# Performance work log

Measured on AMD Instinct MI355X. Metric: run time of the kernel, lower is better.

Reference implementation:

```python
"""Two interleaved layers of a hybrid diffusion / flow-matching backbone over latent tokens.

Layer 0: grouped-query attention (QK-norm, 2-D axial rotary over the latent grid).
Layer 1: multi-head latent attention (low-rank compressed KV, decoupled 2-D axial rotary key, QK-norm).
Each layer is one adaLN-modulated pre-RMSNorm sub-layer whose branch is widened Mamba-block style
(the input projection also yields a SiLU gate path multiplying the branch output before the output projection).
Context tokens form an un-noised prefix through the same weights, modulated by c_ctx, and read only context;
latent tokens read all context keys plus all latent keys in one softmax.

Inputs:  x (BATCH, SEQ, D_MODEL), c (BATCH, D_MODEL), ctx (BATCH, CTX_LEN, D_MODEL), c_ctx (D_MODEL,), layer params.
Output:  latent stream (BATCH, SEQ, D_MODEL).
"""
import jax, jax.numpy as jnp
from jax import lax

D_MODEL = 1024
BATCH = 2
SEQ = 8192
DEPTH = 2

CTX_LEN = 256
GRID_W = 64
Q_BLOCK = 128
ROPE_THETA = 10000.0
NORM_EPS = 1e-6

GQA_HEADS = 16
GQA_KV_HEADS = 4
GQA_GROUP = GQA_HEADS // GQA_KV_HEADS
GQA_HEAD_DIM = 64
GQA_WIDTH = GQA_HEADS * GQA_HEAD_DIM
GQA_KV_WIDTH = GQA_KV_HEADS * GQA_HEAD_DIM
GQA_IN_COLS = 2 * GQA_KV_WIDTH + 2 * GQA_WIDTH
GQA_CTX_COLS = 2 * GQA_KV_WIDTH

MLA_HEADS = 16
MLA_NOPE = 64
MLA_ROPE = 32
MLA_V = 64
MLA_Q_LORA = 384
MLA_KV_LORA = 256
MLA_WIDTH = MLA_HEADS * MLA_V
MLA_CTX_COLS = MLA_KV_LORA + MLA_ROPE
MLA_IN_COLS = MLA_CTX_COLS + MLA_Q_LORA + MLA_WIDTH


def rms_norm(x, w):
    xf = x.astype(jnp.float32)
    y = xf * lax.rsqrt(jnp.mean(xf * xf, axis=-1, keepdims=True) + NORM_EPS)
    return (y * w.astype(jnp.float32)).astype(x.dtype)


def adaln_params(cond, w_mod, b_mod):
    mod = jax.nn.silu(cond) @ w_mod + b_mod
    return jnp.split(mod, 3, axis=-1)


def axial_rope_tables(n_tokens, rot_dim, dtype):
    """cos/sin of shape (n_tokens, rot_dim): first half row index, second half column index."""
    rows = n_tokens // GRID_W
    row = jnp.repeat(jnp.arange(rows, dtype=jnp.float32), GRID_W)
    col = jnp.tile(jnp.arange(GRID_W, dtype=jnp.float32), rows)
    axis_dim = rot_dim // 2
    inv_freq = jnp.power(ROPE_THETA, -jnp.arange(0, axis_dim, 2, dtype=jnp.float32) / axis_dim)
    ang_r = row[:, None] * inv_freq[None, :]
    ang_c = col[:, None] * inv_freq[None, :]
    ang = jnp.concatenate([ang_r, ang_r, ang_c, ang_c], axis=-1)
    return jnp.cos(ang).astype(dtype), jnp.sin(ang).astype(dtype)


def apply_axial_rope(x, cos, sin):
    """x: (B, S, ..., rot_dim); rotate-half applied separately within row and column halves."""
    shape = (1, cos.shape[0]) + (1,) * (x.ndim - 3) + (cos.shape[-1],)
    cos = cos.reshape(shape)
    sin = sin.reshape(shape)
    x1, x2, x3, x4 = jnp.split(x, 4, axis=-1)
    rotated = jnp.concatenate([-x2, x1, -x4, x3], axis=-1)
    return x * cos + rotated * sin


def sweep_query_blocks(fn, *q_arrays):
    """Apply fn to consecutive Q_BLOCK-query blocks of (B, S, ...) arrays; returns (B, S, ...)."""
    B, S = q_arrays[0].shape[:2]
    nb = S // Q_BLOCK
    blocks = tuple(jnp.moveaxis(a.reshape((B, nb, Q_BLOCK) + a.shape[2:]), 1, 0) for a in q_arrays)
    out = lax.map(lambda blk: fn(*blk), blocks)
    out = jnp.moveaxis(out, 0, 1)
    return out.reshape((B, S) + out.shape[3:])


def gqa_attend(q, k, v):
    s = jnp.einsum('bqhgd,bkhd->bhgqk', q, k).astype(jnp.float32) * (GQA_HEAD_DIM ** -0.5)
    p = jax.nn.softmax(s, axis=-1).astype(v.dtype)
    return jnp.einsum('bhgqk,bkhd->bqhgd', p, v)


def mla_attend(q_nope, q_rope, k_nope, k_rope, v):
    s = (jnp.einsum('bqhd,bkhd->bhqk', q_nope, k_nope)
         + jnp.einsum('bqhr,bkr->bhqk', q_rope, k_rope)).astype(jnp.float32) * ((MLA_NOPE + MLA_ROPE) ** -0.5)
    p = jax.nn.softmax(s, axis=-1).astype(v.dtype)
    return jnp.einsum('bhqk,bkhd->bqhd', p, v)


def gqa_mixer(h, hc, p, cos, sin, with_ctx_out):
    B, S, _ = h.shape
    L = hc.shape[1]
    cuts = [GQA_KV_WIDTH, 2 * GQA_KV_WIDTH, 2 * GQA_KV_WIDTH + GQA_WIDTH]
    k, v, q, g = jnp.split(h @ p["w_in"], cuts, axis=-1)
    q = apply_axial_rope(rms_norm(q.reshape(B, S, GQA_KV_HEADS, GQA_GROUP, GQA_HEAD_DIM), p["q_norm"]), cos, sin)
    k = apply_axial_rope(rms_norm(k.reshape(B, S, GQA_KV_HEADS, GQA_HEAD_DIM), p["k_norm"]), cos, sin)
    v = v.reshape(B, S, GQA_KV_HEADS, GQA_HEAD_DIM)
    w_ctx = p["w_in"] if with_ctx_out else p["w_in"][:, :GQA_CTX_COLS]
    proj_c = hc @ w_ctx
    kc = rms_norm(proj_c[..., :GQA_KV_WIDTH].reshape(B, L, GQA_KV_HEADS, GQA_HEAD_DIM), p["k_norm"])
    vc = proj_c[..., GQA_KV_WIDTH:GQA_CTX_COLS].reshape(B, L, GQA_KV_HEADS, GQA_HEAD_DIM)
    k_all = jnp.concatenate([kc, k], axis=1)
    v_all = jnp.concatenate([vc, v], axis=1)
    o = sweep_query_blocks(lambda qb: gqa_attend(qb, k_all, v_all), q).reshape(B, S, GQA_WIDTH)
    y = (o * jax.nn.silu(g)) @ p["w_out"]
    yc = None
    if with_ctx_out:
        qc = rms_norm(proj_c[..., GQA_CTX_COLS:GQA_CTX_COLS + GQA_WIDTH]
                      .reshape(B, L, GQA_KV_HEADS, GQA_GROUP, GQA_HEAD_DIM), p["q_norm"])
        gc = proj_c[..., GQA_CTX_COLS + GQA_WIDTH:]
        oc = gqa_attend(qc, kc, vc).reshape(B, L, GQA_WIDTH)
        yc = (oc * jax.nn.silu(gc)) @ p["w_out"]
    return y, yc


def mla_mixer(h, hc, p, cos, sin, with_ctx_out):
    B, S, _ = h.shape
    L = hc.shape[1]

    def kv_heads(kv_a, k_r, n):
        kv = (rms_norm(kv_a, p["kv_a_norm"]) @ p["w_kv_b"]).reshape(B, n, MLA_HEADS, MLA_NOPE + MLA_V)
        k_nope, v = jnp.split(kv, [MLA_NOPE], axis=-1)
        return rms_norm(k_nope, p["k_nope_norm"]), rms_norm(k_r, p["k_rope_norm"]), v

    def q_heads(q_a, n):
        q = (rms_norm(q_a, p["q_a_norm"]) @ p["w_q_b"]).reshape(B, n, MLA_HEADS, MLA_NOPE + MLA_ROPE)
        q = rms_norm(q, p["q_norm"])
        return jnp.split(q, [MLA_NOPE], axis=-1)

    cuts = [MLA_KV_LORA, MLA_CTX_COLS, MLA_CTX_COLS + MLA_Q_LORA]
    kv_a, k_r, q_a, g = jnp.split(h @ p["w_in"], cuts, axis=-1)
    k_nope, k_rope, v = kv_heads(kv_a, k_r, S)
    k_rope = apply_axial_rope(k_rope, cos, sin)
    q_nope, q_rope = q_heads(q_a, S)
    q_rope = apply_axial_rope(q_rope, cos, sin)
    w_ctx = p["w_in"] if with_ctx_out else p["w_in"][:, :MLA_CTX_COLS]
    proj_c = hc @ w_ctx
    kc_nope, kc_rope, vc = kv_heads(proj_c[..., :MLA_KV_LORA], proj_c[..., MLA_KV_LORA:MLA_CTX_COLS], L)
    kn_all = jnp.concatenate([kc_nope, k_nope], axis=1)
    kr_all = jnp.concatenate([kc_rope, k_rope], axis=1)
    v_all = jnp.concatenate([vc, v], axis=1)
    o = sweep_query_blocks(lambda qn, qr: mla_attend(qn, qr, kn_all, kr_all, v_all), q_nope, q_rope)
    y = (o.reshape(B, S, MLA_WIDTH) * jax.nn.silu(g)) @ p["w_out"]
    yc = None
    if with_ctx_out:
        qc_nope, qc_rope = q_heads(proj_c[..., MLA_CTX_COLS:MLA_CTX_COLS + MLA_Q_LORA], L)
        gc = proj_c[..., MLA_CTX_COLS + MLA_Q_LORA:]
        oc = mla_attend(qc_nope, qc_rope, kc_nope, kc_rope, vc).reshape(B, L, MLA_WIDTH)
        yc = (oc * jax.nn.silu(gc)) @ p["w_out"]
    return y, yc


def hybrid_layer(x, ctx, c, c_ctx, w_mod, b_mod, norm_w, mixer, mixer_params, cos, sin, with_ctx_out):
    shift, scale, gate = adaln_params(c, w_mod, b_mod)
    shift_c, scale_c, gate_c = adaln_params(c_ctx, w_mod, b_mod)
    h = rms_norm(x, norm_w) * (1.0 + scale[:, None, :]) + shift[:, None, :]
    hc = rms_norm(ctx, norm_w) * (1.0 + scale_c) + shift_c
    y, yc = mixer(h, hc, mixer_params, cos, sin, with_ctx_out)
    x = x + gate[:, None, :] * y
    if with_ctx_out:
        ctx = ctx + gate_c * yc
    return x, ctx


def _normal(key, shape, scale):
    return jax.random.normal(key, shape, dtype=jnp.float32) * scale


def _gain(key, n):
    return 1.0 + 0.01 * jax.random.normal(key, (n,), dtype=jnp.float32)


def setup_inputs(seed: int = 0) -> dict:
    key = jax.random.key(seed)
    ks = jax.random.split(key, 24)
    D = D_MODEL
    return {
        "x": _normal(ks[0], (BATCH, SEQ, D), 1.0),
        "c": _normal(ks[1], (BATCH, D), 1.0),
        "ctx": _normal(ks[2], (BATCH, CTX_LEN, D), 1.0),
        "c_ctx": _normal(ks[3], (D,), 1.0),
        "l0_w_mod": _normal(ks[4], (D, 3 * D), 0.5 * D ** -0.5),
        "l0_b_mod": _normal(ks[5], (3 * D,), 0.01),
        "l0_norm": _gain(ks[6], D),
        "l0_w_in": _normal(ks[7], (D, GQA_IN_COLS), D ** -0.5),
        "l0_q_norm": _gain(ks[8], GQA_HEAD_DIM),
        "l0_k_norm": _gain(ks[9], GQA_HEAD_DIM),
        "l0_w_out": _normal(ks[10], (GQA_WIDTH, D), GQA_WIDTH ** -0.5),
        "l1_w_mod": _normal(ks[11], (D, 3 * D), 0.5 * D ** -0.5),
        "l1_b_mod": _normal(ks[12], (3 * D,), 0.01),
        "l1_norm": _gain(ks[13], D),
        "l1_w_in": _normal(ks[14], (D, MLA_IN_COLS), D ** -0.5),
        "l1_kv_a_norm": _gain(ks[15], MLA_KV_LORA),
        "l1_w_kv_b": _normal(ks[16], (MLA_KV_LORA, MLA_HEADS * (MLA_NOPE + MLA_V)), MLA_KV_LORA ** -0.5),
        "l1_q_a_norm": _gain(ks[17], MLA_Q_LORA),
        "l1_w_q_b": _normal(ks[18], (MLA_Q_LORA, MLA_HEADS * (MLA_NOPE + MLA_ROPE)), MLA_Q_LORA ** -0.5),
        "l1_q_norm": _gain(ks[19], MLA_NOPE + MLA_ROPE),
        "l1_k_nope_norm": _gain(ks[20], MLA_NOPE),
        "l1_k_rope_norm": _gain(ks[21], MLA_ROPE),
        "l1_w_out": _normal(ks[22], (MLA_WIDTH, D), MLA_WIDTH ** -0.5),
    }


def reference(x, c, ctx, c_ctx,
              l0_w_mod, l0_b_mod, l0_norm, l0_w_in, l0_q_norm, l0_k_norm, l0_w_out,
              l1_w_mod, l1_b_mod, l1_norm, l1_w_in, l1_kv_a_norm, l1_w_kv_b, l1_q_a_norm, l1_w_q_b,
              l1_q_norm, l1_k_nope_norm, l1_k_rope_norm, l1_w_out):
    n_tokens = x.shape[1]
    cos_a, sin_a = axial_rope_tables(n_tokens, GQA_HEAD_DIM, x.dtype)
    cos_b, sin_b = axial_rope_tables(n_tokens, MLA_ROPE, x.dtype)
    gqa_params = {"w_in": l0_w_in, "q_norm": l0_q_norm, "k_norm": l0_k_norm, "w_out": l0_w_out}
    mla_params = {"w_in": l1_w_in, "kv_a_norm": l1_kv_a_norm, "w_kv_b": l1_w_kv_b,
                  "q_a_norm": l1_q_a_norm, "w_q_b": l1_w_q_b, "q_norm": l1_q_norm,
                  "k_nope_norm": l1_k_nope_norm, "k_rope_norm": l1_k_rope_norm, "w_out": l1_w_out}
    layers = [
        (l0_w_mod, l0_b_mod, l0_norm, gqa_mixer, gqa_params, cos_a, sin_a),
        (l1_w_mod, l1_b_mod, l1_norm, mla_mixer, mla_params, cos_b, sin_b),
    ]
    for i in range(DEPTH):
        w_mod, b_mod, norm_w, mixer, params, cos, sin = layers[i]
        x, ctx = hybrid_layer(x, ctx, c, c_ctx, w_mod, b_mod, norm_w, mixer, params, cos, sin,
                              with_ctx_out=(i < DEPTH - 1))
    return x
```

## Files before the change

### kernel.hip

```cpp
#include <hip/hip_runtime.h>
#include <hip/hip_bf16.h>
#include <cstdio>
#include <cstdint>

#define DEVI __device__ __forceinline__
#define LAS __attribute__((address_space(3)))
#define GAS __attribute__((address_space(1)))

constexpr int NB = 2, SEQ = 8192, DM = 1024, CTXL = 256, TK = SEQ + CTXL;
constexpr int ML = NB * SEQ, MC = NB * CTXL, MT = ML + MC;
constexpr int GRIDW = 64;
constexpr float EPS = 1e-6f;
constexpr float LOG2E = 1.4426950408889634f;
constexpr int N_IN0 = 2560, N_IN1 = 1696, N_IN1P = 1792;
constexpr float C2_GQA = 0.125f * LOG2E;
constexpr float C2_MLA = 0.10206207261596575f * LOG2E;

typedef unsigned short bf16_t;
typedef short bf16x8 __attribute__((ext_vector_type(8)));
typedef short s16x4 __attribute__((ext_vector_type(4)));
typedef float f32x4 __attribute__((ext_vector_type(4)));
typedef float f32x2 __attribute__((ext_vector_type(2)));
typedef float f32x16 __attribute__((ext_vector_type(16)));
typedef unsigned u32x4 __attribute__((ext_vector_type(4)));
typedef unsigned u32x2 __attribute__((ext_vector_type(2)));

DEVI float bf2f(bf16_t v) { return __uint_as_float((unsigned)v << 16); }
DEVI unsigned f2bf(float f) { unsigned u = __float_as_uint(f); return (u + 0x7fffu + ((u >> 16) & 1u)) >> 16; }
DEVI unsigned pk2(float lo, float hi) { return f2bf(lo) | (f2bf(hi) << 16); }
DEVI float wave_sum(float v) {
#pragma unroll
    for (int o = 1; o < 64; o <<= 1) v += __shfl_xor(v, o);
    return v;
}
DEVI float silu_f(float v) { return v / (1.f + __expf(-v)); }
namespace pg8 {
#define PG8_LAS __attribute__((address_space(3)))
typedef unsigned short bf16_t;
typedef short bf16x8 __attribute__((ext_vector_type(8)));
typedef float f32x4 __attribute__((ext_vector_type(4)));
typedef unsigned u32x4 __attribute__((ext_vector_type(4)));
constexpr int BM = 256, BK = 64, HALF = 128, HTB = HALF * BK * 2  , STAGE_BYTES = 8 * HTB, NXCD = 8, WGM = 8;

__host__ __device__ __forceinline__ int lds_byte(int r, int c) { const int st = (r >> 4) * 2 + (c >> 5), rr = r & 15, cc = c & 31, ob = rr * 64 + cc * 2; return st * 1024 + (ob ^ (((ob >> 9) & 1) << 5)); }
__host__ __device__ __forceinline__ void stage_rc(int b, int& R, int& C) { const int st = b / 1024, sb = b % 1024, swz = sb ^ (((sb >> 9) & 1) << 5); R = (st >> 1) * 16 + swz / 64; C = (st & 1) * 32 + (swz % 64) / 2; }
__host__ __device__ __forceinline__ int perm32(int rho) { const int n = rho >> 4, i = rho & 15; return 8 * (i >> 2) + 4 * n + (i & 3); }

struct Unit { int pm, pn; };
struct Gemm { const bf16_t* A; const bf16_t* Bt; int M, N, K; };

struct StaticOrder {
    int nM, nN, nwg, G, c;
    __host__ __device__ void init(int M, int N, int G_, int c_) { nM = M / BM; nN = N / BM; nwg = nM * nN; G = G_; c = c_; }
    __host__ __device__ bool next(int i, Unit& u) const {
        const long L = (long)i * G + c; if (L >= nwg) return false;
        int wgid = (int)L; { const int q = nwg / NXCD, r = nwg % NXCD, xcd = wgid % NXCD, off = wgid / NXCD; wgid = (xcd < r ? xcd * (q + 1) : r * (q + 1) + (xcd - r) * q) + off; }
        const int nig = WGM * nN, gid = wgid / nig, fm = gid * WGM, gsz = (nM - fm) < WGM ? (nM - fm) : WGM;
        u.pm = fm + ((wgid % nig) % gsz); u.pn = (wgid % nig) / gsz; return true;
    }
    __device__ __forceinline__ void a_ready(const Unit&) const {}
    __device__ __forceinline__ void done(const Unit&) const {}
};


struct ROrder {
    int pm0, nM, nN, nwg, G, c;
    __host__ __device__ void init(int pm0_, int npm, int N, int G_, int c_) { pm0 = pm0_; nM = npm; nN = N / BM; nwg = nM * nN; G = G_; c = c_; }
    __host__ __device__ bool next(int i, Unit& u) const {
        const long L = (long)i * G + c; if (L >= nwg) return false;
        int wgid = (int)L; { const int q = nwg / NXCD, r = nwg % NXCD, xcd = wgid % NXCD, off = wgid / NXCD; wgid = (xcd < r ? xcd * (q + 1) : r * (q + 1) + (xcd - r) * q) + off; }
        const int nig = WGM * nN, gid = wgid / nig, fm = gid * WGM, gsz = (nM - fm) < WGM ? (nM - fm) : WGM;
        u.pm = pm0 + fm + ((wgid % nig) % gsz); u.pn = (wgid % nig) / gsz; return true;
    }
    __device__ __forceinline__ void a_ready(const Unit&) const {}
    __device__ __forceinline__ void done(const Unit&) const {}
};

struct EpiF32 {
    static constexpr bool PERM = true, AFTER_DRAIN = false;
    float* O; int ldc; int pmbase;
    __device__ __forceinline__ void operator()(const f32x4 (&acc)[2][2][4][2], const Unit& u, int wr, int wc, int fr, int fq) const {
        const int row0 = (u.pm - pmbase) * BM + wr * 64 + fr, col0 = u.pn * BM + wc * 32 + 8 * fq;
#pragma unroll
        for (int ai = 0; ai < 2; ++ai)
#pragma unroll
            for (int m = 0; m < 4; ++m) { float* rowp = O + (size_t)(row0 + ai * HALF + m * 16) * ldc + col0;
#pragma unroll
                for (int bj = 0; bj < 2; ++bj) { *(f32x4*)(rowp + bj * HALF) = acc[ai][bj][m][0]; *(f32x4*)(rowp + bj * HALF + 4) = acc[ai][bj][m][1]; } }
    }
};

DEVI unsigned cvt_pk_bf16(float lo, float hi) { unsigned r; asm volatile("v_cvt_pk_bf16_f32 %0, %1, %2" : "=v"(r) : "v"(lo), "v"(hi)); return r; }
DEVI u32x4 pack8(const f32x4 a, const f32x4 b) { u32x4 w; w.x = cvt_pk_bf16(a[0], a[1]); w.y = cvt_pk_bf16(a[2], a[3]); w.z = cvt_pk_bf16(b[0], b[1]); w.w = cvt_pk_bf16(b[2], b[3]); return w; }
DEVI float quad_sum(float s) { s += __shfl_xor(s, 16); s += __shfl_xor(s, 32); return s; }
DEVI float sq4(const f32x4 v) { return (v[0] * v[0] + v[1] * v[1]) + (v[2] * v[2] + v[3] * v[3]); }
DEVI f32x4 silu4(const f32x4 v) { f32x4 o; o[0] = silu_f(v[0]); o[1] = silu_f(v[1]); o[2] = silu_f(v[2]); o[3] = silu_f(v[3]); return o; }
DEVI int key_slot(int R) { return R < ML ? (R >> 13) * TK + CTXL + (R & (SEQ - 1)) : ((R - ML) >> 8) * TK + ((R - ML) & 255); }
DEVI void rot4(f32x4& x1, f32x4& x2, const f32x4 cs01, const f32x4 cs23) {
    const f32x4 c = {cs01[0], cs01[2], cs23[0], cs23[2]}, s = {cs01[1], cs01[3], cs23[1], cs23[3]};
    const f32x4 a = x1 * c - x2 * s, b = x2 * c + x1 * s; x1 = a; x2 = b;
}

DEVI int drope32(int i) { const int fq = i >> 3, n = (i >> 2) & 1, j = i & 3; return 16 * (fq >> 1) + 8 * n + 4 * (fq & 1) + j; }
DEVI int wmap(int mode, int p) {
    const int pn = p >> 8, q = p & 255, bj = q >> 7, wc = (q >> 5) & 3, i = q & 31;
    switch (mode) {
    case 1: {
        if (pn == 0 || (pn >= 2 && pn <= 5)) { const int fq = i >> 3, n = (i >> 2) & 1, j = i & 3; return 256 * pn + 64 * wc + 32 * bj + 16 * n + 4 * fq + j; }
        return p; }
    case 2: {
        if (pn == 0) return q;
        if (pn == 1) return 288 + q;
        if (pn == 2) { if (wc < 2) return 288 + 256 + 64 * wc + 32 * bj + i; if (wc == 2 && bj == 0) return 256 + drope32(i); return -1; }
        return 672 + 256 * (pn - 3) + q; }
    case 3: { const int head = 2 * pn + (wc >> 1), type = wc & 1; return 128 * head + 64 * type + 32 * bj + i; }
    case 4: { const int head = 2 * pn + (wc >> 1), type = wc & 1; if (type == 0) return 96 * head + 32 * bj + i; return bj == 0 ? 96 * head + 64 + drope32(i) : -1; }
    default: return p;
    }
}

struct EpiIn0 {
    static constexpr bool PERM = true, AFTER_DRAIN = false;
    const float* qn; const float* kn; const f32x4* tabA; bf16_t* K0; bf16_t* V0; bf16_t* Q0; bf16_t* G0;
    __device__ __forceinline__ void operator()(const f32x4 (&acc)[2][2][4][2], const Unit& u, int wr, int wc, int fr_, int fq_) const {
        int fr = fr_, fq = fq_; asm volatile("" : "+v"(fr), "+v"(fq));
        const int pn = u.pn; const bool lat = u.pm < ML / BM;
        if (pn == 0 || (pn >= 2 && pn <= 5)) {
            const float* wsrc = pn == 0 ? kn : qn; const float outs = pn == 0 ? 1.f : C2_GQA;
            f32x4 wv[2][2];
#pragma unroll
            for (int bj = 0; bj < 2; ++bj)
#pragma unroll
                for (int n = 0; n < 2; ++n) wv[bj][n] = *(const f32x4*)(wsrc + 32 * bj + 16 * n + 4 * fq) * outs;
#pragma unroll
            for (int ai = 0; ai < 2; ++ai)
#pragma unroll
                for (int m = 0; m < 4; ++m) {
                    const int R = u.pm * BM + ai * HALF + wr * 64 + m * 16 + fr;
                    f32x4 x[2][2]; float ss = 0.f;
#pragma unroll
                    for (int bj = 0; bj < 2; ++bj)
#pragma unroll
                        for (int n = 0; n < 2; ++n) { x[bj][n] = acc[ai][bj][m][n]; ss += sq4(x[bj][n]); }
                    const float rinv = rsqrtf(quad_sum(ss) * (1.f / 64.f) + EPS);
#pragma unroll
                    for (int bj = 0; bj < 2; ++bj)
#pragma unroll
                        for (int n = 0; n < 2; ++n) x[bj][n] = x[bj][n] * rinv * wv[bj][n];
                    if (lat) { const int t = R & (SEQ - 1), trow = t >> 6, tcol = t & 63;
                        const f32x4* tr = tabA + (trow * 16 + 4 * fq) / 2; const f32x4* tc = tabA + (tcol * 16 + 4 * fq) / 2;
                        rot4(x[0][0], x[0][1], tr[0], tr[1]); rot4(x[1][0], x[1][1], tc[0], tc[1]); }
                    if (pn == 0) { bf16_t* dst = K0 + (size_t)key_slot(R) * 256 + wc * 64 + 8 * fq;
                        *(u32x4*)dst = pack8(x[0][0], x[0][1]); *(u32x4*)(dst + 32) = pack8(x[1][0], x[1][1]); }
// ... 385 lines not shown
                        GAPA21(C0, C0 = MFMA(kfr[0], qrr[0], C0), P1[8], P1[9],           pw3[0] = PKW(P1, 8),  pw3); \
                        GAPA21(C1, C1 = MFMA(kfr[1], qrr[0], C1), P1[10], P1[11],         pw3[1] = PKW(P1, 10), pw3); \
                        GAPA21(C0, C0 = MFMA(kfr[2], qrr[1], C0), P1[12], P1[13],         pw3[2] = PKW(P1, 12), pw3); \
                        GAPA21(C1, C1 = MFMA(kfr[3], qrr[1], C1), P1[14], P1[15],         pw3[3] = PKW(P1, 14), pw3); \
    } \
    l_reg += sacc; \
    if (GK) DMA_K((t) + 3, sl_cur); if (GV) DMA_V((t) + 1, VSL(sl_next)); \
    SBAR(); \
    GAPB(o[0] = MFMA(PAF(0), VFR(0), o[0]), C0, 0); \
    KRD(GL, 0); GAPB(o[1] = MFMA(PAF(0), VFR(4), o[1]), C0, 4); \
    KRD(GL, 1); GAPB(o[0] = MFMA(PAF(1), VFR(1), o[0]), C0, 8); \
    KRD(GL, 2); GAPB(o[1] = MFMA(PAF(1), VFR(5), o[1]), C0, 12); \
    KRD(GL, 3); GAPB(o[0] = MFMA(PAF(2), VFR(2), o[0]), C1, 0); \
    KRR(GL, 0); GAPB(o[1] = MFMA(PAF(2), VFR(6), o[1]), C1, 4); \
    KRR(GL, 1); GAPB(o[0] = MFMA(PAF(3), VFR(3), o[0]), C1, 8); \
    GAPB(o[1] = MFMA(PAF(3), VFR(7), o[1]), C1, 12); \
    } while (0)
    int t = 1;
    for (; t + 5 < NT; t += 2) {
        STEP(pB0, pB1, pA0, pA1, t, true, true, true);     WAIT_BAR(2); ROT();
        STEP(pA0, pA1, pB0, pB1, t + 1, true, true, true); WAIT_BAR(2); ROT();
    }
#define ENDW(tt) do { if ((tt) + 3 < NT) { WAIT_BAR(2); } else if ((tt) + 2 < NT) { WAIT_BAR(1); } else { WAIT_BAR(0); } } while (0)
    for (; t + 1 < NT; t += 2) {
        STEP(pB0, pB1, pA0, pA1, t, (t + 3 < NT), (t + 1 < NT), (t + 1 < NT));         ENDW(t);     ROT();
        STEP(pA0, pA1, pB0, pB1, t + 1, (t + 4 < NT), (t + 2 < NT), (t + 2 < NT));     ENDW(t + 1); ROT();
    }
    STEP(pB0, pB1, pA0, pA1, NT - 1, false, false, false);
    { float sacc = pB0[0] + pB0[1];
#pragma unroll
      for (int r = 2; r < 16; ++r) sacc += pB0[r];
#pragma unroll
      for (int r = 0; r < 16; ++r) sacc += pB1[r];
      l_reg += sacc;
      pw0 = (u32x4){PKW(pB0, 0), PKW(pB0, 2), PKW(pB0, 4), PKW(pB0, 6)}; pw1 = (u32x4){PKW(pB0, 8), PKW(pB0, 10), PKW(pB0, 12), PKW(pB0, 14)};
      pw2 = (u32x4){PKW(pB1, 0), PKW(pB1, 2), PKW(pB1, 4), PKW(pB1, 6)}; pw3 = (u32x4){PKW(pB1, 8), PKW(pB1, 10), PKW(pB1, 12), PKW(pB1, 14)};
      const lds_cptr vp_ = vp0 + VSL(sl_cur); _Pragma("unroll") for (int i = 0; i < 8; ++i) VRD(i);
      o[0] = MFMA(PAF(0), VFR(0), o[0]); o[1] = MFMA(PAF(0), VFR(4), o[1]); o[0] = MFMA(PAF(1), VFR(1), o[0]); o[1] = MFMA(PAF(1), VFR(5), o[1]);
      o[0] = MFMA(PAF(2), VFR(2), o[0]); o[1] = MFMA(PAF(2), VFR(6), o[1]); o[0] = MFMA(PAF(3), VFR(3), o[0]); o[1] = MFMA(PAF(3), VFR(7), o[1]); }
    { auto rr = __builtin_amdgcn_permlane32_swap(__float_as_uint(l_reg), __float_as_uint(l_reg), false, false); l_reg = __uint_as_float(rr[0]) + __uint_as_float(rr[1]); }
    if (hi == 0) wsf[32 + r32] = l_reg; asm volatile("s_waitcnt lgkmcnt(0)" ::: "memory");
    float rli[16];
#pragma unroll
    for (int r = 0; r < 16; ++r) rli[r] = __builtin_amdgcn_rcpf(wsf[32 + crow(r, hi)]);
    bf16_t* stg = (bf16_t*)(lds + LDS_OST) + wid * 2048;
#pragma unroll
    for (int r = 0; r < 16; ++r) { const int orow = crow(r, hi);
#pragma unroll
        for (int d0 = 0; d0 < 2; ++d0) stg[orow * 64 + d0 * 32 + r32] = (bf16_t)f2bf(o[d0][r] * rli[r]); }
    asm volatile("s_waitcnt lgkmcnt(0)" ::: "memory");
#pragma unroll
    for (int i = 0; i < 4; ++i) { const int row = i * 8 + (lane >> 3), ch = lane & 7; const size_t goff = (size_t)(wid * 32 + row) * ldo + ch * 8;
        const u32x4 ov = *(const u32x4*)(stg + row * 64 + ch * 8); const u32x4 gv = *(const u32x4*)(G + goff); u32x4 w;
#pragma unroll
        for (int q = 0; q < 4; ++q) { const float lo = __uint_as_float(ov[q] << 16) * __uint_as_float(gv[q] << 16), hh = __uint_as_float(ov[q] & 0xffff0000u) * __uint_as_float(gv[q] & 0xffff0000u); w[q] = cvtpk(lo, hh); }
        *(u32x4*)(O + goff) = w; }
    asm volatile("s_waitcnt lgkmcnt(0)\n\ts_barrier" ::: "memory");
#undef DMA_K
#undef DMA_V
#undef VSL
#undef ROT
#undef EX
#undef KLOADALL
#undef PKW
#undef PAF
#undef VFR
#undef VRD
#undef KRD
#undef KRR
#undef GAPA4
#undef GAPA3
#undef GAPA31
#undef GAPA21
#undef GAPB
#undef STEP
#undef ENDW
}
#undef SBAR
#undef PIN
#undef MFMA
#undef WAIT_BAR
}

#include <hip/hip_cooperative_groups.h>
namespace cg = cooperative_groups;
constexpr int NWAVES = 8, NTHREADS = 512, LDS_BYTES = 147456, RING_BYTES = 131072;
constexpr size_t MiB = 1u << 20;
constexpr size_t WS_MOD = 1 * MiB;
constexpr size_t WS_TABA = WS_MOD + 128 * 1024;
constexpr size_t WS_TABB = WS_TABA + 32 * 1024;
constexpr size_t WS_WIN0 = 2 * MiB;
constexpr size_t WS_WOUT0 = 7 * MiB;
constexpr size_t WS_WIN1 = 9 * MiB;
constexpr size_t WS_WKVB = 13 * MiB;
constexpr size_t WS_WQB = 14 * MiB;
constexpr size_t WS_WOUT1 = 16 * MiB;
constexpr size_t WS_X1C = 18 * MiB;
constexpr size_t WS_H = 20 * MiB;
constexpr size_t WS_Q = 53 * MiB;
constexpr size_t WS_K = 86 * MiB;
constexpr size_t WS_V0 = 95 * MiB;
constexpr size_t WS_G = 120 * MiB;
constexpr size_t WS_V1 = 153 * MiB;
constexpr size_t WS_KVA = 186 * MiB;
constexpr size_t WS_QA = 195 * MiB;
constexpr size_t WS_Q1R = 207 * MiB;
constexpr size_t WS_KR = 223 * MiB;
constexpr size_t WS_SSKV = 225 * MiB;
constexpr size_t WS_SSQ = 226 * MiB;
constexpr size_t WS_SSH = 227 * MiB;
constexpr size_t WS_END = 256 * MiB;
static_assert(WS_K + (size_t)NB * TK * DM * 2 <= WS_G && WS_G + (size_t)MT * DM * 2 <= WS_V1 && WS_V1 + (size_t)NB * TK * DM * 2 <= WS_KVA && WS_SSH + (size_t)ML * 32 * 4 <= WS_END, "ws map");

struct Args { const float* in[23]; float* out; unsigned char* ws; int ph_lo, ph_hi, coop, pad; };

DEVI void phase0(const Args& a, unsigned char* ws, LAS unsigned char* lds, int vb, int G) {
    const int tid = threadIdx.x, wave = tid >> 6, lane = tid & 63;
    float* mod = (float*)(ws + WS_MOD);
    if (vb < 96) {
        LAS float* sc = (LAS float*)lds; LAS float* red = sc + 3 * 1024;
        const int layer = vb / 48, cs = vb % 48; const float* w = a.in[layer ? 11 : 4]; const float* bb = a.in[layer ? 12 : 5];
        for (int i = tid; i < 3072; i += NTHREADS) { const int r = i >> 10, k = i & 1023; const float v = r < 2 ? a.in[1][r * 1024 + k] : a.in[3][k]; sc[i] = v / (1.f + expf(-v)); }
        __syncthreads();
        const int col = cs * 64 + lane; float a0 = 0.f, a1 = 0.f, a2 = 0.f;
#pragma unroll 8
        for (int k = wave * 128; k < wave * 128 + 128; ++k) { const float wv = w[(size_t)k * 3072 + col]; a0 += sc[k] * wv; a1 += sc[1024 + k] * wv; a2 += sc[2048 + k] * wv; }
        red[(wave * 3 + 0) * 64 + lane] = a0; red[(wave * 3 + 1) * 64 + lane] = a1; red[(wave * 3 + 2) * 64 + lane] = a2;
        __syncthreads();
        if (tid < 192) { const int r = tid >> 6; float s = 0.f;
#pragma unroll
            for (int q = 0; q < 8; ++q) s += red[(q * 3 + r) * 64 + lane];
            mod[(size_t)(layer * 3 + r) * 3072 + col] = s + bb[col]; }
        __syncthreads();
    } else if (vb == 96) {
        f32x2* tabA = (f32x2*)(ws + WS_TABA); f32x2* tabB = (f32x2*)(ws + WS_TABB);
        for (int i = tid; i < 128 * 24; i += NTHREADS) {
            if (i < 128 * 16) { const int pos = i >> 4, f = i & 15; const float invf = powf(10000.f, -(float)f / 16.f); float cs_, sn_; sincos_pos((float)pos * invf, cs_, sn_); tabA[i] = (f32x2){cs_, sn_}; }
            else { const int j = i - 128 * 16, pos = j >> 3, f = j & 7; const float invf = powf(10000.f, -(float)f / 8.f); float cs_, sn_; sincos_pos((float)pos * invf, cs_, sn_); tabB[j] = (f32x2){cs_, sn_}; } }
    }
    struct WD { int src, K, Nsrc, Np, mode, ks; size_t dst; };
    const WD wd[6] = {{7, 1024, N_IN0, 2560, 1, -1, WS_WIN0}, {10, 1024, 1024, 1024, 0, -1, WS_WOUT0}, {14, 1024, N_IN1, N_IN1P, 2, -1, WS_WIN1},
                      {16, 256, 2048, 2048, 3, 15, WS_WKVB}, {18, 384, 1536, 2048, 4, 17, WS_WQB}, {22, 1024, 1024, 1024, 0, -1, WS_WOUT1}};
#pragma unroll
    for (int m = 0; m < 6; ++m) {
        const float* W = a.in[wd[m].src]; const float* ks = wd[m].ks >= 0 ? a.in[wd[m].ks] : nullptr; bf16_t* Bt = (bf16_t*)(ws + wd[m].dst);
        const int K = wd[m].K, Nsrc = wd[m].Nsrc, Np = wd[m].Np, total = Np * (K / 8);
        for (int i = vb * NTHREADS + tid; i < total; i += G * NTHREADS) {
            const int p = i % Np, k8 = i / Np; int cc = pg8::wmap(wd[m].mode, p); if (cc >= Nsrc) cc = -1;
            float v[8];
#pragma unroll
            for (int j = 0; j < 8; ++j) { const int k = k8 * 8 + j; v[j] = cc >= 0 ? W[(size_t)k * Nsrc + cc] * (ks ? ks[k] : 1.f) : 0.f; }
            u32x4 o; o.x = pk2(v[0], v[1]); o.y = pk2(v[2], v[3]); o.z = pk2(v[4], v[5]); o.w = pk2(v[6], v[7]);
            *(u32x4*)(Bt + (size_t)p * K + k8 * 8) = o;
        }
    }
}

DEVI void phase_prep(const float* xa, const float* xb, const float* nw, const float* mod, bf16_t* H, int gw, int NGW, int lane) {
    for (int row = gw; row < MT; row += NGW) {
        const int r = row < SEQ ? 0 : (row < ML ? 1 : 2);
        const float* src = row < ML ? xa + (size_t)row * DM : xb + (size_t)(row - ML) * DM;
        f32x4 v[4]; float ss = 0.f;
#pragma unroll
        for (int j = 0; j < 4; ++j) { v[j] = *(const f32x4*)(src + 4 * lane + 256 * j); ss += (v[j].x * v[j].x + v[j].y * v[j].y) + (v[j].z * v[j].z + v[j].w * v[j].w); }
        const float rinv = rsqrtf(wave_sum(ss) * (1.f / DM) + EPS);
#pragma unroll
        for (int j = 0; j < 4; ++j) { const int cidx = 4 * lane + 256 * j; const f32x4 w = *(const f32x4*)(nw + cidx);
            const f32x4 sh = *(const f32x4*)(mod + (size_t)r * 3072 + cidx), scl = *(const f32x4*)(mod + (size_t)r * 3072 + 1024 + cidx);
            const f32x4 h = (v[j] * rinv) * w * (scl + 1.f) + sh;
            u32x2 o; o.x = pk2(h.x, h.y); o.y = pk2(h.z, h.w); *(u32x2*)(H + (size_t)row * DM + cidx) = o; }
    }
}

__global__ void __launch_bounds__(NTHREADS, 2) mega(Args a) {
    extern __shared__ __attribute__((aligned(16))) unsigned char lds[];
    const int tid = threadIdx.x, lane = tid & 63; const int wave = __builtin_amdgcn_readfirstlane(tid >> 6);
    const int G = gridDim.x, bx = blockIdx.x; const int vcu = (G % 8 == 0) ? (bx % 8) * (G / 8) + bx / 8 : bx;
    unsigned char* ws = a.ws; float* out = a.out;
    const float* x = a.in[0]; const float* ctx = a.in[2];
    float* mod = (float*)(ws + WS_MOD); const f32x4* tabA = (const f32x4*)(ws + WS_TABA); const f32x4* tabB = (const f32x4*)(ws + WS_TABB);
    bf16_t* H = (bf16_t*)(ws + WS_H); bf16_t* Qb = (bf16_t*)(ws + WS_Q); bf16_t* K0 = (bf16_t*)(ws + WS_K); bf16_t* V0 = (bf16_t*)(ws + WS_V0); bf16_t* K1 = (bf16_t*)(ws + WS_K);
    bf16_t* Gb = (bf16_t*)(ws + WS_G); bf16_t* V1 = (bf16_t*)(ws + WS_V1); bf16_t* KVA = (bf16_t*)(ws + WS_KVA); bf16_t* QA = (bf16_t*)(ws + WS_QA); bf16_t* Q1R = (bf16_t*)(ws + WS_Q1R);
    bf16_t* O0 = (bf16_t*)(ws + WS_V1); bf16_t* O1 = (bf16_t*)(ws + WS_H); bf16_t* KR = (bf16_t*)(ws + WS_KR); float* SSKV = (float*)(ws + WS_SSKV); float* SSQ = (float*)(ws + WS_SSQ); float* SSH = (float*)(ws + WS_SSH); float* X1c = (float*)(ws + WS_X1C);
    const int lo = a.ph_lo, hi_ = a.ph_hi;
#ifndef ONLY_PHASE
#define ONLY_PHASE -1
#endif
#define IN(k) ((ONLY_PHASE < 0 || ONLY_PHASE == (k)) && lo <= (k) && (k) < hi_)
#ifndef MK_REP_MASK
#define MK_REP_MASK 0
#endif
#define REPS(k) (((MK_REP_MASK >> (k)) & 1) ? 2 : 1)
#define SEAM(k) do { if (IN(k) && IN((k) + 1)) { cg::this_grid().sync(); } } while (0)
    PG8_LAS unsigned char* ring = (PG8_LAS unsigned char*)lds;

    if (IN(0)) for (int rep_ = 0; rep_ < REPS(0); ++rep_) { phase0(a, ws, (LAS unsigned char*)lds, bx, G); } SEAM(0);
    if (IN(1)) for (int rep_ = 0; rep_ < REPS(1); ++rep_) { phase_prep(x, ctx, a.in[6], mod, H, vcu * NWAVES + wave, G * NWAVES, lane); } SEAM(1);
    if (IN(2)) for (int rep_ = 0; rep_ < REPS(2); ++rep_) { pg8::Gemm g{H, (const bf16_t*)(ws + WS_WIN0), MT, N_IN0, 1024}; pg8::ROrder S; S.init(0, MT / 256, N_IN0, G, bx);
        pg8::EpiIn0 E{a.in[8], a.in[9], tabA, K0, V0, Qb, Gb};
        pg8::gemm_phase<pg8::EpiIn0, pg8::ROrder, true, true>(ring, g, S, E); } SEAM(2);
    if (IN(3)) for (int rep_ = 0; rep_ < REPS(3); ++rep_) {
        const int xg = vcu >> 5, c = vcu & 31, b = xg >> 2, kvh = xg & 3; const size_t kbase = (size_t)b * TK * 256 + kvh * 64;
        for (int i = 0; i < 4; ++i) { const int h = kvh * 4 + i; const size_t q0 = ((size_t)b * SEQ + c * 256) * DM + h * 64;
            afast::attn_unit<0>(Qb + q0, DM, nullptr, nullptr, K0 + kbase, 256, nullptr, V0 + kbase, 256, TK / 64, O0 + q0, Gb + q0, DM, (char*)lds); }
        if (c < 4) { const int h = kvh * 4 + c; const size_t q0 = ((size_t)ML + b * CTXL) * DM + h * 64;
            afast::attn_unit<0>(Qb + q0, DM, nullptr, nullptr, K0 + kbase, 256, nullptr, V0 + kbase, 256, CTXL / 64, O0 + q0, Gb + q0, DM, (char*)lds); }
    } SEAM(3);
    if (IN(4)) for (int rep_ = 0; rep_ < REPS(4); ++rep_) { pg8::Gemm g{O0, (const bf16_t*)(ws + WS_WOUT0), MT, 1024, 1024}; pg8::ROrder S; S.init(0, MT / 256, 1024, G, bx);
        pg8::EpiOut E{x, ctx, out, X1c, mod + 2048};
        pg8::gemm_phase<pg8::EpiOut, pg8::ROrder, true, true>(ring, g, S, E); } SEAM(4);
    if (IN(5)) for (int rep_ = 0; rep_ < REPS(5); ++rep_) { phase_prep(out, X1c, a.in[13], mod + 3 * 3072, H, vcu * NWAVES + wave, G * NWAVES, lane); } SEAM(5);
    if (IN(6)) for (int rep_ = 0; rep_ < REPS(6); ++rep_) { pg8::Gemm g{H, (const bf16_t*)(ws + WS_WIN1), MT, N_IN1P, 1024}; pg8::In1Order S; S.init(G, bx);
        pg8::EpiIn1 E{a.in[21], tabB, KVA, SSKV, QA, SSQ, KR, Gb};
        pg8::gemm_phase<pg8::EpiIn1, pg8::In1Order, true, true>(ring, g, S, E); } SEAM(6);
    if (IN(7)) for (int rep_ = 0; rep_ < REPS(7); ++rep_) {
        { pg8::Gemm g{KVA, (const bf16_t*)(ws + WS_WKVB), MT, 2048, 256}; pg8::ROrder S; S.init(0, MT / 256, 2048, G, bx);
          pg8::EpiKvb E{SSKV, a.in[20], K1, V1};
          pg8::gemm_phase<pg8::EpiKvb, pg8::ROrder, true, true>(ring, g, S, E); }
        { pg8::Gemm g{QA, (const bf16_t*)(ws + WS_WQB), ML, 2048, 384}; pg8::ROrder S; S.init(0, ML / 256, 2048, G, bx);
          pg8::EpiQb E{SSQ, a.in[19], tabB, Qb, Q1R, SSH};
          pg8::gemm_phase<pg8::EpiQb, pg8::ROrder, true, true>(ring, g, S, E); }
    } SEAM(7);
    if (IN(8)) for (int rep_ = 0; rep_ < REPS(8); ++rep_) {
        const int xg = vcu >> 5, c = vcu & 31;
        for (int i = 0; i < 4; ++i) { const int s = xg + 8 * i, b = s >> 4, h = s & 15; const size_t row0 = (size_t)b * SEQ + c * 256, q0 = row0 * DM + h * 64;
            afast::attn_unit<1>(Qb + q0, DM, Q1R + row0 * 512 + h * 32, SSH + (row0 * 16 + h) * 2, K1 + (size_t)b * TK * DM + h * 64, DM, KR + (size_t)b * TK * 32,
                                V1 + (size_t)b * TK * DM + h * 64, DM, TK / 64, O1 + q0, Gb + q0, DM, (char*)lds); }
    } SEAM(8);
    if (IN(9)) { pg8::Gemm g{O1, (const bf16_t*)(ws + WS_WOUT1), ML, 1024, 1024}; pg8::ROrder S; S.init(0, ML / 256, 1024, G, bx);
        pg8::EpiOut E{out, nullptr, out, nullptr, mod + 3 * 3072 + 2048};
        pg8::gemm_phase<pg8::EpiOut, pg8::ROrder, true, true>(ring, g, S, E); }
#undef IN
#undef SEAM
}

constexpr int NPHASE = 10;
#ifndef MK_ONE_LAUNCH
#define MK_ONE_LAUNCH 1
#endif
extern "C" void kernel_launch(void* const* d_in, const int* in_sizes, int n_in, void* d_out, int out_size, void* d_ws, size_t ws_size, hipStream_t stream) {
    static int grid = 0;
    if (grid == 0) {
        if (n_in != 23 || out_size != ML * DM || ws_size < WS_END) { fprintf(stderr, "kernel_launch: unexpected shapes n_in %d out %d ws %zu\n", n_in, out_size, ws_size); grid = -1; return; }
        int dev = 0, cus = 0, per_cu = 0;
        if (hipGetDevice(&dev) != hipSuccess || hipDeviceGetAttribute(&cus, hipDeviceAttributeMultiprocessorCount, dev) != hipSuccess) { grid = -1; return; }
        if (hipFuncSetAttribute((const void*)mega, hipFuncAttributeMaxDynamicSharedMemorySize, LDS_BYTES) != hipSuccess) { fprintf(stderr, "kernel_launch: hipFuncSetAttribute failed\n"); grid = -1; return; }
        if (hipOccupancyMaxActiveBlocksPerMultiprocessor(&per_cu, (const void*)mega, NTHREADS, LDS_BYTES) != hipSuccess || per_cu < 1) { fprintf(stderr, "kernel_launch: occupancy query says %d\n", per_cu); grid = -1; return; }
        grid = cus;
        if (grid != 256) fprintf(stderr, "kernel_launch: %d CUs (built for 256)\n", grid);
    }
    if (grid < 0) return;
    Args a{};
    for (int i = 0; i < 23; ++i) a.in[i] = (const float*)d_in[i];
    a.out = (float*)d_out; a.ws = (unsigned char*)d_ws;
#if MK_ONE_LAUNCH
    a.ph_lo = 0; a.ph_hi = NPHASE; a.coop = 1;
    void* args[] = {&a};
    const hipError_t e = hipLaunchCooperativeKernel((const void*)mega, dim3(grid), dim3(NTHREADS), args, LDS_BYTES, stream);
    if (e != hipSuccess) fprintf(stderr, "kernel_launch: cooperative launch failed: %s (grid %d)\n", hipGetErrorString(e), grid);
#else
    for (int p = 0; p < NPHASE; ++p) { a.ph_lo = p; a.ph_hi = p + 1; a.coop = 0; hipLaunchKernelGGL(mega, dim3(grid), dim3(NTHREADS), LDS_BYTES, stream, a); }
    const hipError_t le = hipPeekAtLastError();
    if (le != hipSuccess) fprintf(stderr, "kernel_launch: launch failed: %s\n", hipGetErrorName(le));
#endif
}
```

Before: 1.885 ms.

## Replace cooperative grid syncs with hierarchical per-XCD atomic barrier

Swaps cg::this_grid().sync() at every phase seam except the first for a custom two-level barrier. Blocks first arrive on a per-XCD counter, then one leader per XCD arrives on a top-level counter, using relaxed agent-scope atomics with explicit fences. A timeout escape is included, and a per-launch hipMemsetAsync clears the barrier words. The GEMM scheduler also gains a repetition count, so profiling repeats are folded into the tile loop instead of an outer loop. The aim is to cut grid-wide synchronisation latency, at the cost of an extra memset per launch and a hand-rolled barrier whose correctness depends on the memory-ordering fences.

```diff
diff --git a/kernel.hip b/kernel.hip
--- a/kernel.hip
+++ b/kernel.hip
@@ -64,11 +64,11 @@
 
 
 struct ROrder {
-    int pm0, nM, nN, nwg, G, c;
-    __host__ __device__ void init(int pm0_, int npm, int N, int G_, int c_) { pm0 = pm0_; nM = npm; nN = N / BM; nwg = nM * nN; G = G_; c = c_; }
+    int pm0, nM, nN, nwg, G, c, rep;
+    __host__ __device__ void init(int pm0_, int npm, int N, int G_, int c_, int rep_ = 1) { pm0 = pm0_; nM = npm; nN = N / BM; nwg = nM * nN; G = G_; c = c_; rep = rep_; }
     __host__ __device__ bool next(int i, Unit& u) const {
-        const long L = (long)i * G + c; if (L >= nwg) return false;
-        int wgid = (int)L; { const int q = nwg / NXCD, r = nwg % NXCD, xcd = wgid % NXCD, off = wgid / NXCD; wgid = (xcd < r ? xcd * (q + 1) : r * (q + 1) + (xcd - r) * q) + off; }
+        const long L = (long)i * G + c; if (L >= (long)nwg * rep) return false;
+        int wgid = (int)(L % nwg); { const int q = nwg / NXCD, r = nwg % NXCD, xcd = wgid % NXCD, off = wgid / NXCD; wgid = (xcd < r ? xcd * (q + 1) : r * (q + 1) + (xcd - r) * q) + off; }
         const int nig = WGM * nN, gid = wgid / nig, fm = gid * WGM, gsz = (nM - fm) < WGM ? (nM - fm) : WGM;
         u.pm = pm0 + fm + ((wgid % nig) % gsz); u.pn = (wgid % nig) / gsz; return true;
     }
@@ -620,6 +620,76 @@
 #undef WAIT_BAR
 }
 
+#define RLX_AGENT __ATOMIC_RELAXED, __HIP_MEMORY_SCOPE_AGENT
+#define XB_TMO      128
+#define XB_XCNT(j)  (256  + 64 * (j))
+#define XB_XSUB(j)  (1280 + 64 * (j))
+#define XB_XGEN(j)  (2304 + 64 * (j))
+#define XB_TOP      3328
+#define XB_TOPGEN   3392
+#define XCD_BAR_WORDS 3456
+#define XB_SPIN_CAP (1u << 18)
+
+__device__ __forceinline__ unsigned xb_ld(unsigned* p)              { return __hip_atomic_load(p, __ATOMIC_RELAXED, __HIP_MEMORY_SCOPE_AGENT); }
+__device__ __forceinline__ unsigned xb_add(unsigned* p, unsigned v) { return __hip_atomic_fetch_add(p, v, __ATOMIC_RELAXED, __HIP_MEMORY_SCOPE_AGENT); }
+__device__ __forceinline__ unsigned xb_xcc_id() { return (unsigned)__builtin_amdgcn_s_getreg((3 << 11) | 20) & 0xFu; }
+#define XB_SPIN(cond, bar) do { unsigned _sp = 0; while (cond) { __builtin_amdgcn_s_sleep(1); \
+    if ((++_sp & 255u) == 0u) { if (xb_ld(&(bar)[XB_TMO])) break; if (_sp > XB_SPIN_CAP) { atomicAdd(&(bar)[XB_TMO], 1u); break; } } } } while (0)
+
+struct XcdBarrier {
+    unsigned* bar; unsigned x;
+    volatile LAS unsigned* st;
+};
+
+__device__ __forceinline__ XcdBarrier xcd_barrier_post(unsigned* bar, volatile LAS unsigned* st) {
+    XcdBarrier b; b.bar = bar; b.x = xb_xcc_id(); b.st = st;
+    if (threadIdx.x == 0) (void)xb_add(&bar[XB_XCNT(b.x)], 1u);
+    return b;
+}
+__device__ __forceinline__ void xcd_barrier_complete(unsigned* bar, unsigned x, unsigned& nloc, unsigned& nx) {
+    const unsigned G = gridDim.x * gridDim.y * gridDim.z;
+    unsigned sum, cnt, mine, sp = 0u;
+    for (;;) {
+        sum = 0u; cnt = 0u; mine = 0u;
+#pragma unroll
+        for (unsigned j = 0; j < 16; ++j) { const unsigned c = xb_ld(&bar[XB_XCNT(j)]); sum += c; cnt += (c > 0u) ? 1u : 0u; mine = (j == x) ? c : mine; }
+        if (sum == G) break;
+        __builtin_amdgcn_s_sleep(1);
+        if ((++sp & 255u) == 0u) { if (xb_ld(&bar[XB_TMO])) break; if (sp > XB_SPIN_CAP) { atomicAdd(&bar[XB_TMO], 1u); break; } }
+    }
+    nloc = mine > 0u ? mine : 1u; nx = cnt > 0u ? cnt : 1u;
+}
+
+__device__ __forceinline__ void xcd_barrier(const XcdBarrier& b) {
+    asm volatile("s_waitcnt vmcnt(0)" ::: "memory");
+    __syncthreads();
+    if (threadIdx.x == 0) {
+        unsigned* bar = b.bar;
+        __builtin_amdgcn_s_waitcnt(0);
+        unsigned nloc = b.st[0], nx = b.st[1];
+        if (nloc == 0u) { xcd_barrier_complete(bar, b.x, nloc, nx); b.st[0] = nloc; b.st[1] = nx; }
+        const unsigned old = xb_add(&bar[XB_XSUB(b.x)], 1u);
+        const unsigned gen = old / nloc;
+        if (old + 1u == (gen + 1u) * nloc) {
+            __builtin_amdgcn_fence(__ATOMIC_RELEASE, "agent");
+            asm volatile("s_waitcnt vmcnt(0)" ::: "memory");
+            const unsigned og = xb_add(&bar[XB_TOP], 1u);
+            const unsigned tg = og / nx;
+            if (og + 1u == (tg + 1u) * nx) xb_add(&bar[XB_TOPGEN], 1u);
+            else XB_SPIN(xb_ld(&bar[XB_TOPGEN]) == tg, bar);
+            __builtin_amdgcn_fence(__ATOMIC_ACQUIRE, "agent");
+            xb_add(&bar[XB_XGEN(b.x)], 1u);
+            asm volatile("s_waitcnt vmcnt(0)" ::: "memory");
+        } else {
+            XB_SPIN(xb_ld(&bar[XB_XGEN(b.x)]) == gen, bar);
+            __builtin_amdgcn_fence(__ATOMIC_ACQUIRE, "agent");
+            asm volatile("s_waitcnt vmcnt(0)" ::: "memory");
+        }
+    }
+    __syncthreads();
+}
+
+
 #include <hip/hip_cooperative_groups.h>
 namespace cg = cooperative_groups;
 constexpr int NWAVES = 8, NTHREADS = 512, LDS_BYTES = 147456, RING_BYTES = 131072;
@@ -729,12 +799,17 @@
 #define MK_REP_MASK 0
 #endif
 #define REPS(k) (((MK_REP_MASK >> (k)) & 1) ? 2 : 1)
-#define SEAM(k) do { if (IN(k) && IN((k) + 1)) { cg::this_grid().sync(); } } while (0)
+#define SEAM(k) do { if (IN(k) && IN((k) + 1)) { if ((k) == 0) cg::this_grid().sync(); else xcd_barrier(xbar); } } while (0)
     PG8_LAS unsigned char* ring = (PG8_LAS unsigned char*)lds;
+    volatile LAS unsigned* xst = (volatile LAS unsigned*)((LAS unsigned char*)lds + RING_BYTES + 512);
+    if (tid < 4) xst[tid] = 0u;
+    __syncthreads();
+    XcdBarrier xbar; xbar.bar = (unsigned*)ws; xbar.x = 0; xbar.st = xst;
+    if (a.coop) xbar = xcd_barrier_post((unsigned*)ws, xst);
 
     if (IN(0)) for (int rep_ = 0; rep_ < REPS(0); ++rep_) { phase0(a, ws, (LAS unsigned char*)lds, bx, G); } SEAM(0);
     if (IN(1)) for (int rep_ = 0; rep_ < REPS(1); ++rep_) { phase_prep(x, ctx, a.in[6], mod, H, vcu * NWAVES + wave, G * NWAVES, lane); } SEAM(1);
-    if (IN(2)) for (int rep_ = 0; rep_ < REPS(2); ++rep_) { pg8::Gemm g{H, (const bf16_t*)(ws + WS_WIN0), MT, N_IN0, 1024}; pg8::ROrder S; S.init(0, MT / 256, N_IN0, G, bx);
+    if (IN(2)) { pg8::Gemm g{H, (const bf16_t*)(ws + WS_WIN0), MT, N_IN0, 1024}; pg8::ROrder S; S.init(0, MT / 256, N_IN0, G, bx, REPS(2));
         pg8::EpiIn0 E{a.in[8], a.in[9], tabA, K0, V0, Qb, Gb};
         pg8::gemm_phase<pg8::EpiIn0, pg8::ROrder, true, true>(ring, g, S, E); } SEAM(2);
     if (IN(3)) for (int rep_ = 0; rep_ < REPS(3); ++rep_) {
@@ -744,18 +819,18 @@
         if (c < 4) { const int h = kvh * 4 + c; const size_t q0 = ((size_t)ML + b * CTXL) * DM + h * 64;
             afast::attn_unit<0>(Qb + q0, DM, nullptr, nullptr, K0 + kbase, 256, nullptr, V0 + kbase, 256, CTXL / 64, O0 + q0, Gb + q0, DM, (char*)lds); }
     } SEAM(3);
-    if (IN(4)) for (int rep_ = 0; rep_ < REPS(4); ++rep_) { pg8::Gemm g{O0, (const bf16_t*)(ws + WS_WOUT0), MT, 1024, 1024}; pg8::ROrder S; S.init(0, MT / 256, 1024, G, bx);
+    if (IN(4)) { pg8::Gemm g{O0, (const bf16_t*)(ws + WS_WOUT0), MT, 1024, 1024}; pg8::ROrder S; S.init(0, MT / 256, 1024, G, bx, REPS(4));
         pg8::EpiOut E{x, ctx, out, X1c, mod + 2048};
         pg8::gemm_phase<pg8::EpiOut, pg8::ROrder, true, true>(ring, g, S, E); } SEAM(4);
     if (IN(5)) for (int rep_ = 0; rep_ < REPS(5); ++rep_) { phase_prep(out, X1c, a.in[13], mod + 3 * 3072, H, vcu * NWAVES + wave, G * NWAVES, lane); } SEAM(5);
-    if (IN(6)) for (int rep_ = 0; rep_ < REPS(6); ++rep_) { pg8::Gemm g{H, (const bf16_t*)(ws + WS_WIN1), MT, N_IN1P, 1024}; pg8::In1Order S; S.init(G, bx);
+    if (IN(6)) { pg8::Gemm g{H, (const bf16_t*)(ws + WS_WIN1), MT, N_IN1P, 1024}; pg8::In1Order S; S.init(G, bx);
         pg8::EpiIn1 E{a.in[21], tabB, KVA, SSKV, QA, SSQ, KR, Gb};
         pg8::gemm_phase<pg8::EpiIn1, pg8::In1Order, true, true>(ring, g, S, E); } SEAM(6);
-    if (IN(7)) for (int rep_ = 0; rep_ < REPS(7); ++rep_) {
-        { pg8::Gemm g{KVA, (const bf16_t*)(ws + WS_WKVB), MT, 2048, 256}; pg8::ROrder S; S.init(0, MT / 256, 2048, G, bx);
+    if (IN(7)) {
+        { pg8::Gemm g{KVA, (const bf16_t*)(ws + WS_WKVB), MT, 2048, 256}; pg8::ROrder S; S.init(0, MT / 256, 2048, G, bx, REPS(7));
           pg8::EpiKvb E{SSKV, a.in[20], K1, V1};
           pg8::gemm_phase<pg8::EpiKvb, pg8::ROrder, true, true>(ring, g, S, E); }
-        { pg8::Gemm g{QA, (const bf16_t*)(ws + WS_WQB), ML, 2048, 384}; pg8::ROrder S; S.init(0, ML / 256, 2048, G, bx);
+        { pg8::Gemm g{QA, (const bf16_t*)(ws + WS_WQB), ML, 2048, 384}; pg8::ROrder S; S.init(0, ML / 256, 2048, G, bx, REPS(7));
           pg8::EpiQb E{SSQ, a.in[19], tabB, Qb, Q1R, SSH};
           pg8::gemm_phase<pg8::EpiQb, pg8::ROrder, true, true>(ring, g, S, E); }
     } SEAM(7);
@@ -788,6 +863,7 @@
         if (grid != 256) fprintf(stderr, "kernel_launch: %d CUs (built for 256)\n", grid);
     }
     if (grid < 0) return;
+    if (hipMemsetAsync(d_ws, 0, 16384, stream) != hipSuccess) { fprintf(stderr, "kernel_launch: memset failed\n"); return; }
     Args a{};
     for (int i = 0; i < 23; ++i) a.in[i] = (const float*)d_in[i];
     a.out = (float*)d_out; a.ws = (unsigned char*)d_ws;
```

Result: faster. 1.729 ms (-8.3%).
